# Kernel optimization log

Measured on AMD Instinct MI355X. Metric: run time of the kernel, lower is better.

The kernel has to match this reference:

```python
import jax
import jax.numpy as jnp
from jax import lax

D_MODEL = 2048
BATCH = 16
SEQ = 2048
DEPTH = 4

GRID_W = 64
CTX_LEN = 256
N_MIXERS = 2
N_RWKV = (DEPTH + N_MIXERS - 1) // N_MIXERS
N_MLSTM = DEPTH // N_MIXERS
N_DIRS = 2
NORM_EPS = 1e-6

RWKV_HEAD = 64
RWKV_HEADS = D_MODEL // RWKV_HEAD
DECAY_LORA = 96
ICLR_LORA = 96
VRES_LORA = 64
GATE_LORA = 256
RWKV_GN_EPS = RWKV_HEAD * 1e-5

MLSTM_HEADS = 8
MLSTM_DV = D_MODEL // MLSTM_HEADS
MLSTM_DK = MLSTM_DV // 2
MLSTM_QK = MLSTM_HEADS * MLSTM_DK
MLSTM_V = MLSTM_HEADS * MLSTM_DV
MLSTM_PROJ = 2 * MLSTM_QK + 2 * MLSTM_V + N_DIRS * 2 * MLSTM_HEADS
CHUNK = 64
GATE_CAP = 15.0

D_FF = ((8 * D_MODEL + 767) // 768) * 256


def _rmsnorm(x, g):
    x32 = x.astype(jnp.float32)
    y = x32 * lax.rsqrt(jnp.mean(x32 * x32, axis=-1, keepdims=True) + NORM_EPS)
    return (y * g.astype(jnp.float32)).astype(x.dtype)


def _head_layernorm(y, n_heads, eps):
    shp = y.shape
    y32 = y.astype(jnp.float32).reshape(shp[:-1] + (n_heads, shp[-1] // n_heads))
    mu = jnp.mean(y32, axis=-1, keepdims=True)
    var = jnp.mean(jnp.square(y32 - mu), axis=-1, keepdims=True)
    return ((y32 - mu) * lax.rsqrt(var + eps)).reshape(shp)


def _grid_shift(h):
    b, t, d = h.shape
    rows = t // GRID_W
    q = d // 4
    g = h.reshape(b, rows, GRID_W, d)
    left = jnp.pad(g[:, :, :-1, :q], ((0, 0), (0, 0), (1, 0), (0, 0)))
    right = jnp.pad(g[:, :, 1:, q:2 * q], ((0, 0), (0, 0), (0, 1), (0, 0)))
    up = jnp.pad(g[:, :-1, :, 2 * q:3 * q], ((0, 0), (1, 0), (0, 0), (0, 0)))
    down = jnp.pad(g[:, 1:, :, 3 * q:], ((0, 0), (0, 1), (0, 0), (0, 0)))
    return jnp.concatenate([left, right, up, down], axis=-1).reshape(b, t, d)


def _seq_shift(h):
    half = h.shape[-1] // 2
    prev = jnp.pad(h[:, :-1, :half], ((0, 0), (1, 0), (0, 0)))
    nxt = jnp.pad(h[:, 1:, half:], ((0, 0), (0, 1), (0, 0)))
    return jnp.concatenate([prev, nxt], axis=-1)


def _dwconv_grid(u, w, bias):
    b, t, ch = u.shape
    rows = t // GRID_W
    y = lax.conv_general_dilated(u.reshape(b, rows, GRID_W, ch), w[:, :, None, :].astype(u.dtype),
                                 (1, 1), 'SAME', dimension_numbers=('NHWC', 'HWIO', 'NHWC'),
                                 feature_group_count=ch)
    return y.reshape(b, t, ch) + bias


def _dwconv_seq(u, w, bias):
    ch = u.shape[-1]
    y = lax.conv_general_dilated(u, w[:, None, :].astype(u.dtype), (1,), 'SAME',
                                 dimension_numbers=('NWC', 'WIO', 'NWC'), feature_group_count=ch)
    return y + bias


def _to_dirs(c_fwd, x_fwd, c_bwd, x_bwd):
    fwd = jnp.concatenate([c_fwd, x_fwd], axis=1)
    bwd = jnp.concatenate([jnp.flip(c_bwd, 1), jnp.flip(x_bwd, 1)], axis=1)
    return jnp.stack([fwd, bwd], axis=0)


def _from_dirs(y, l):
    yf, yb = y[0], y[1]
    return (yf[:, :l] + jnp.flip(yb[:, :l], 1), yf[:, l:] + jnp.flip(yb[:, l:], 1))


def _swiglu(h, w_in, w_out):
    u = h @ w_in
    return (jax.nn.silu(u[..., :D_FF]) * u[..., D_FF:]) @ w_out


def _rwkv7_scan(r, decay, k, v, z, b):
    nz, nb, tt, nh, n = r.shape
    tfirst = lambda a: jnp.moveaxis(a, 2, 0).astype(jnp.float32)

    def step(s, inp):
        r_t, w_t, k_t, v_t, z_t, b_t = inp
        sz = jnp.einsum('zbhvk,zbhk->zbhv', s, z_t)
        s = s * w_t[..., None, :] + sz[..., :, None] * b_t[..., None, :] + v_t[..., :, None] * k_t[..., None, :]
        return s, jnp.einsum('zbhvk,zbhk->zbhv', s, r_t)

    s0 = jnp.zeros((nz, nb, nh, n, n), jnp.float32)
    _, y = lax.scan(step, s0, (tfirst(r), tfirst(decay), tfirst(k), tfirst(v), tfirst(z), tfirst(b)))
    return jnp.moveaxis(y, 0, 2)


def _rwkv7_project(h, xx, p, v_first):
    xr, xw, xk, xv, xa, xg = [h + xx * p['mu'][n] for n in range(6)]
    r = xr @ p['w_r']
    k = xk @ p['w_k']
    v = xv @ p['w_v']
    if v_first is not None:
        v = v + (v_first - v) * jax.nn.sigmoid(p['v0'] + (xv @ p['v1']) @ p['v2'])
    w_pre = p['w0'][:, None, None, :] + jnp.einsum(
        'zbtr,zrd->zbtd', jnp.tanh(jnp.einsum('btd,zdr->zbtr', xw, p['w1'])), p['w2'])
    decay = jnp.exp(-jnp.exp(-jax.nn.softplus(-w_pre.astype(jnp.float32)) - 0.5))
    a = jax.nn.sigmoid(p['a0'][:, None, None, :] + jnp.einsum(
        'zbtr,zrd->zbtd', jnp.einsum('btd,zdr->zbtr', xa, p['a1']), p['a2']))
    g = jax.nn.sigmoid(xg @ p['g1']) @ p['g2']
    kk = (k * p['k_k']).astype(jnp.float32).reshape(k.shape[:-1] + (RWKV_HEADS, RWKV_HEAD))
    kk = (kk / jnp.maximum(jnp.linalg.norm(kk, axis=-1, keepdims=True), 1e-12)).reshape(k.shape).astype(k.dtype)
    k_mod = k * (1 + (a - 1) * p['k_a'])
    return r, decay, k_mod, v, -kk, kk * a, g


def _rwkv7_mixer(hx, hc, p, v_first, need_ctx):
    nb, t, d = hx.shape
    l = hc.shape[1]
    vf_c, vf_x = (None, None) if v_first is None else v_first
    rx, dx, kx, vx, zx, bx, gx = _rwkv7_project(hx, _grid_shift(hx) - hx, p, vf_x)
    rc, dc, kc, vc, zc, bc, gc = _rwkv7_project(hc, _seq_shift(hc) - hc, p, vf_c)
    heads = lambda a: a.reshape(a.shape[:-1] + (RWKV_HEADS, RWKV_HEAD))
    shared = lambda u_c, u_x: heads(_to_dirs(u_c, u_x, u_c, u_x))
    split = lambda u_c, u_x: heads(_to_dirs(u_c[0], u_x[0], u_c[1], u_x[1]))
    y = _rwkv7_scan(shared(rc, rx), split(dc, dx), split(kc, kx), shared(vc, vx), shared(zc, zx), split(bc, bx))
    y_c, y_x = _from_dirs(y.reshape(N_DIRS, nb, l + t, d), l)

    def readout(y_s, r, k_mod, v, g):
        yn = _head_layernorm(y_s, RWKV_HEADS, RWKV_GN_EPS) * p['ln_w'] + p['ln_b']
        rk = heads(r[None] * k_mod * p['r_k'].reshape(-1)).sum(-1).sum(0)
        bonus = (rk[..., None] * heads(v)).reshape(v.shape)
        return ((yn + bonus) * g).astype(hx.dtype) @ p['w_o']

    out_x = readout(y_x, rx, kx, vx, gx)
    out_c = readout(y_c, rc, kc, vc, gc) if need_ctx else None
    return out_x, out_c, (vc, vx)


def _mlstm_chunkwise(q, k, v, ig, lf):
    nz, nb, tt, nh, dk = q.shape
    dv = v.shape[-1]
    nc = tt // CHUNK

    def chunks(a):
        a = a.astype(jnp.float32).reshape((nz, nb, nc, CHUNK, nh) + a.shape[4:])
        return jnp.swapaxes(jnp.moveaxis(a, 2, 0), 3, 4)

    causal = jnp.tril(jnp.ones((CHUNK, CHUNK), dtype=bool))

    def step(carry, inp):
        c_st, n_st, m_st = carry
        qc, kc, vc, ic, fc = inp
        bcum = jnp.cumsum(fc, axis=-1)
        log_d = jnp.where(causal, bcum[..., :, None] - bcum[..., None, :] + ic[..., None, :], -jnp.inf)
        log_inter = bcum + m_st[..., None]
        m_t = jnp.maximum(log_inter, jnp.max(log_d, axis=-1))
        s = jnp.einsum('zbhtd,zbhjd->zbhtj', qc, kc) * jnp.exp(log_d - m_t[..., None])
        w_inter = jnp.exp(log_inter - m_t)
        num = w_inter[..., None] * jnp.einsum('zbhtd,zbhde->zbhte', qc, c_st) + jnp.einsum('zbhtj,zbhje->zbhte', s, vc)
        den = w_inter * jnp.einsum('zbhtd,zbhd->zbht', qc, n_st) + jnp.sum(s, axis=-1)
        h_out = num / jnp.maximum(jnp.abs(den), jnp.exp(-m_t))[..., None]
        b_end = bcum[..., -1]
        a_j = b_end[..., None] - bcum + ic
        m_new = jnp.maximum(b_end + m_st, jnp.max(a_j, axis=-1))
        wk = jnp.exp(a_j - m_new[..., None])[..., None] * kc
        dec = jnp.exp(b_end + m_st - m_new)
        c_st = dec[..., None, None] * c_st + jnp.einsum('zbhjd,zbhje->zbhde', wk, vc)
        n_st = dec[..., None] * n_st + jnp.sum(wk, axis=-2)
        return (c_st, n_st, m_new), h_out

    init = (jnp.zeros((nz, nb, nh, dk, dv), jnp.float32), jnp.zeros((nz, nb, nh, dk), jnp.float32),
            jnp.zeros((nz, nb, nh), jnp.float32))
    _, hs = lax.scan(step, init, (chunks(q), chunks(k), chunks(v), chunks(ig), chunks(lf)))
    hs = jnp.moveaxis(jnp.swapaxes(hs, 3, 4), 0, 2)
    return hs.reshape(nz, nb, tt, nh, dv).astype(v.dtype)


def _mlstm_mixer(hx, hc, p, need_ctx):
    nb, t, d = hx.shape
    l = hc.shape[1]

    def project(h, conv):
        u = h @ p['w_in']
        qk = jax.nn.silu(conv(u[..., :2 * MLSTM_QK]))
        v = u[..., 2 * MLSTM_QK:2 * MLSTM_QK + MLSTM_V]
        o = u[..., 2 * MLSTM_QK + MLSTM_V:2 * MLSTM_QK + 2 * MLSTM_V]
        gates = u[..., 2 * MLSTM_QK + 2 * MLSTM_V:].reshape(u.shape[:-1] + (N_DIRS, 2, MLSTM_HEADS)) + p['b_gate']
        gates = GATE_CAP * jnp.tanh(gates.astype(jnp.float32) / GATE_CAP)
        q = qk[..., :MLSTM_QK] * (MLSTM_DK ** -0.5)
        k = qk[..., MLSTM_QK:]
        return q, k, v, o, gates[..., 0, :], jax.nn.log_sigmoid(gates[..., 1, :])

    qx, kx, vx, ox, ix, fx = project(hx, lambda a: _dwconv_grid(a, p['conv_w'], p['conv_b']))
    qc, kc, vc, oc, ic, fc = project(hc, lambda a: _dwconv_seq(a, p['conv_w'][1], p['conv_b']))
    hd = lambda a, dh: a.reshape(a.shape[:-1] + (MLSTM_HEADS, dh))
    q = hd(_to_dirs(qc, qx, qc, qx), MLSTM_DK)
    k = hd(_to_dirs(kc, kx, kc, kx), MLSTM_DK)
    v = hd(_to_dirs(vc, vx, vc, vx), MLSTM_DV)
    ig = _to_dirs(ic[:, :, 0], ix[:, :, 0], ic[:, :, 1], ix[:, :, 1])
    lf = _to_dirs(fc[:, :, 0], fx[:, :, 0], fc[:, :, 1], fx[:, :, 1])
    h = _mlstm_chunkwise(q, k, v, ig, lf).reshape(N_DIRS, nb, l + t, MLSTM_V)
    h_c, h_x = _from_dirs(h, l)

    def readout(h_s, o):
        hn = _head_layernorm(h_s, MLSTM_HEADS, NORM_EPS) * p['norm_w']
        return (hn * jax.nn.sigmoid(o.astype(jnp.float32))).astype(hx.dtype) @ p['w_out']

    out_x = readout(h_x, ox)
    out_c = readout(h_c, oc) if need_ctx else None
    return out_x, out_c


def setup_inputs(seed: int = 0) -> dict:
    key = jax.random.key(seed)
    ks = iter(jax.random.split(key, 64))
    d = D_MODEL
    na, nbl = N_RWKV, N_MLSTM
    nrm = lambda shape, scale: jax.random.normal(next(ks), shape, jnp.float32) * scale
# ... rest of the reference not shown
```

## Files before the change

kernel.hip:

```cpp
#include <hip/hip_runtime.h>
#include <cstdio>
#include <cstdint>

#define LAS __attribute__((address_space(3)))
#define GAS __attribute__((address_space(1)))
typedef unsigned short bf16_t;
typedef short bf16x8 __attribute__((ext_vector_type(8)));
typedef short bf16x4 __attribute__((ext_vector_type(4)));
typedef float f32x4 __attribute__((ext_vector_type(4)));
typedef float f32x2 __attribute__((ext_vector_type(2)));
typedef unsigned u32x4 __attribute__((ext_vector_type(4)));
typedef unsigned u32x2 __attribute__((ext_vector_type(2)));
#define LDS_WAIT() asm volatile("s_waitcnt lgkmcnt(0)" ::: "memory")
#define LDS_BARRIER() asm volatile("s_waitcnt lgkmcnt(0)\n\ts_barrier" ::: "memory")
#define VM_WAIT() asm volatile("s_waitcnt vmcnt(0)" ::: "memory")

constexpr int D = 2048, NB = 16, SEQ = 2048, CTXL = 256, SROW = 2304, T = NB * SROW;
constexpr int NGRP = 2, BG = 8, TG = BG * SROW;
constexpr int DFF = 5632;
constexpr int RH = 32;
constexpr int MH = 8, MDV = 256, MDK = 128, MPROJ = 6176, ULD = 6144;
constexpr int MODLD = 6 * D;
constexpr int NIN = 37;
enum { I_X = 0, I_C, I_CTX, I_CCTX, I_MODW, I_MODB, I_NORMG, I_FINALG, I_MU, I_WR, I_WK, I_WV, I_WO, I_W0, I_W1, I_W2, I_A0, I_A1, I_A2, I_G1, I_G2, I_KK, I_KA, I_RK, I_LNW, I_LNB,
// ... 117 lines not shown
#endif
namespace pg8 {
constexpr int BM = 256, BK = 64, HALF = 128, HTB = HALF * BK * 2  , STAGE_BYTES = 8 * HTB, NXCD = 8, WGM = 8;

__host__ __device__ __forceinline__ int lds_byte(int r, int c) { const int st = (r >> 4) * 2 + (c >> 5), rr = r & 15, cc = c & 31, ob = rr * 64 + cc * 2; return st * 1024 + (ob ^ (((ob >> 9) & 1) << 5)); }
__host__ __device__ __forceinline__ void stage_rc(int b, int& R, int& C) { const int st = b / 1024, sb = b % 1024, swz = sb ^ (((sb >> 9) & 1) << 5); R = (st >> 1) * 16 + swz / 64; C = (st & 1) * 32 + (swz % 64) / 2; }
__host__ __device__ __forceinline__ int perm32(int rho) { const int n = rho >> 4, i = rho & 15; return 8 * (i >> 2) + 4 * n + (i & 3); }

struct Unit { int pm, pn; };
struct Gemm { const bf16_t* A; const bf16_t* Bt; int M, N, K; };

struct StaticOrder {
    int nM, nN, nwg, G, c;
    __host__ __device__ void init(int M, int N, int G_, int c_) { nM = M / BM; nN = N / BM; nwg = nM * nN; G = G_; c = c_; }
    __host__ __device__ bool next(int i, Unit& u) const {
        const long L = (long)i * G + c; if (L >= nwg) return false;
        int wgid = (int)L; { const int q = nwg / NXCD, r = nwg % NXCD, xcd = wgid % NXCD, off = wgid / NXCD; wgid = (xcd < r ? xcd * (q + 1) : r * (q + 1) + (xcd - r) * q) + off; }
        const int nig = WGM * nN, gid = wgid / nig, fm = gid * WGM, gsz = (nM - fm) < WGM ? (nM - fm) : WGM;
        u.pm = fm + ((wgid % nig) % gsz); u.pn = (wgid % nig) / gsz; return true;
    }
    __device__ __forceinline__ void a_ready(const Unit&) const {}
    __device__ __forceinline__ void done(const Unit&) const {}
};
__device__ __forceinline__ unsigned cvt_pk_bf16(float lo, float hi) { unsigned r; asm volatile("v_cvt_pk_bf16_f32 %0, %1, %2" : "=v"(r) : "v"(lo), "v"(hi)); return r; }
template <class Epi, class Sched, bool ALIGN_EPI = false, bool SP2 = false>
__device__ __forceinline__ void gemm_phase(LAS unsigned char* lds, const Gemm g, const Sched& S, const Epi& E) {
    int tid_ = threadIdx.x; asm volatile("" : "+v"(tid_));
    const int tid = tid_, wid = __builtin_amdgcn_readfirstlane(tid >> 6), lane = tid & 63, wr = wid >> 2, wc = wid & 3, fr = lane & 15, fq = lane >> 4;
    const int K = g.K, nt = K / BK;
    unsigned voffA[2], voffB[2];
#pragma unroll
    for (int i = 0; i < 2; ++i) { int R, C; stage_rc(tid * 16 + i * 8192, R, C); const int Rb = Epi::PERM ? ((R & ~31) + perm32(R & 31)) : R;
        voffA[i] = (unsigned)(R * K + C) * 2u; voffB[i] = (unsigned)(Rb * K + C) * 2u; }
    const size_t kstep = (size_t)(BK * 2);
    const size_t hstep = (size_t)HALF * K * 2;
    const size_t tstep = 2 * hstep;
    const unsigned ldsw = (unsigned)wid * 1024u;
    const int aoff = lds_byte(wr * 64 + fr, fq * 8), boff = lds_byte(wc * 32 + fr, fq * 8);
#define PG8_SA(b, h) (((b) * 2 + (h)) * HTB)
#define PG8_SB(b, h) ((4 + (b) * 2 + (h)) * HTB)
#define PG8_STAGE(bufoff, gbase, voff) do { _Pragma("unroll") for (int _i = 0; _i < 2; ++_i) \
        __builtin_amdgcn_global_load_lds((const unsigned*)((const char*)(gbase) + (voff)[_i]), (LAS unsigned*)(lds + (bufoff) + ldsw + _i * 8192), 16, 0, 0); } while (0)
#define PG8_LDA(dst, b, h) do { _Pragma("unroll") for (int m = 0; m < 4; ++m) _Pragma("unroll") for (int k = 0; k < 2; ++k) dst[m][k] = *(const LAS bf16x8*)(lds + PG8_SA(b, h) + aoff + m * 2048 + k * 1024); } while (0)
#define PG8_LDB(dst, b, h) do { _Pragma("unroll") for (int n = 0; n < 2; ++n) _Pragma("unroll") for (int k = 0; k < 2; ++k) dst[n][k] = *(const LAS bf16x8*)(lds + PG8_SB(b, h) + boff + n * 2048 + k * 1024); } while (0)
#define PG8_MMA(ai, bj, At, Bt) do { __builtin_amdgcn_s_setprio(1); _Pragma("unroll") for (int m = 0; m < 4; ++m) _Pragma("unroll") for (int n = 0; n < 2; ++n) _Pragma("unroll") for (int k = 0; k < 2; ++k) \
        acc[ai][bj][m][n] = __builtin_amdgcn_mfma_f32_16x16x32_bf16(Bt[n][k], At[m][k], acc[ai][bj][m][n], 0, 0, 0); __builtin_amdgcn_s_setprio(0); } while (0)
#define PG8_WAIT_V(n) asm volatile("s_waitcnt vmcnt(" #n ")" ::: "memory")
#define PG8_WAIT_L(n) asm volatile("s_waitcnt lgkmcnt(" #n ")" ::: "memory")
#define PG8_BAR __builtin_amdgcn_s_barrier()
#define PG8_SCHED __builtin_amdgcn_sched_barrier(0)
    Unit cur, nxt; int ui = 0;
    if (!S.next(0, cur)) return;
    f32x4 acc[2][2][4][2];
#pragma unroll
    for (int a = 0; a < 2; ++a)
#pragma unroll
        for (int b = 0; b < 2; ++b)
#pragma unroll
            for (int m = 0; m < 4; ++m)
#pragma unroll
                for (int n = 0; n < 2; ++n) acc[a][b][m][n] = (f32x4){0.f, 0.f, 0.f, 0.f};
    bf16x8 At[4][2], B0[2][2], B1[2][2];
    const char* cA = (const char*)g.A + (size_t)cur.pm * tstep; const char* cB = (const char*)g.Bt + (size_t)cur.pn * tstep;
    S.a_ready(cur);
    if constexpr (SP2) {
        PG8_STAGE(PG8_SB(0, 0), cB, voffB); PG8_STAGE(PG8_SB(0, 1), cB + hstep, voffB); PG8_STAGE(PG8_SA(0, 0), cA, voffA); PG8_STAGE(PG8_SA(0, 1), cA + hstep, voffA);
        if (wr == 1) PG8_BAR;
        PG8_WAIT_V(2); PG8_BAR;
        PG8_STAGE(PG8_SB(1, 0), cB + kstep, voffB); PG8_STAGE(PG8_SA(1, 0), cA + kstep, voffA); PG8_STAGE(PG8_SB(1, 1), cB + hstep + kstep, voffB);
        PG8_WAIT_V(6); PG8_BAR;
    } else {
        PG8_STAGE(PG8_SB(0, 0), cB, voffB); PG8_STAGE(PG8_SA(0, 0), cA, voffA); PG8_STAGE(PG8_SB(0, 1), cB + hstep, voffB); PG8_STAGE(PG8_SA(0, 1), cA + hstep, voffA);
        if (wr == 1) PG8_BAR;
        PG8_WAIT_V(4); PG8_BAR;
        PG8_STAGE(PG8_SB(1, 0), cB + kstep, voffB); PG8_STAGE(PG8_SA(1, 0), cA + kstep, voffA); PG8_STAGE(PG8_SB(1, 1), cB + hstep + kstep, voffB);
        PG8_WAIT_V(6); PG8_BAR;
    }
    for (;;) {
        const bool has_next = S.next(ui + 1, nxt);
        const char* nA = has_next ? (const char*)g.A + (size_t)nxt.pm * tstep : cA; const char* nB = has_next ? (const char*)g.Bt + (size_t)nxt.pn * tstep : cB;
#pragma unroll 1
        for (int t = 0; t < nt; t += 2) {
            const bool last = (t == nt - 2);
            const char* a1 = cA + (size_t)(t + 1) * kstep;
            const char* a2 = last ? nA : cA + (size_t)(t + 2) * kstep; const char* b2 = last ? nB : cB + (size_t)(t + 2) * kstep;
            const char* a3 = a2 + kstep; const char* b3 = b2 + kstep;
            if (last && has_next) S.a_ready(nxt);
            if constexpr (SP2) {
            PG8_LDB(B0, 0, 0); PG8_LDB(B1, 0, 1); PG8_SCHED; PG8_LDA(At, 0, 0); PG8_STAGE(PG8_SA(1, 1), a1 + hstep, voffA);
            PG8_WAIT_V(8); PG8_WAIT_L(0); PG8_BAR; PG8_MMA(0, 0, At, B0); PG8_MMA(0, 1, At, B1); PG8_BAR; PG8_SCHED;
            PG8_LDA(At, 0, 1); PG8_STAGE(PG8_SB(0, 0), b2, voffB); PG8_STAGE(PG8_SB(0, 1), b2 + hstep, voffB); PG8_STAGE(PG8_SA(0, 0), a2, voffA);
            PG8_WAIT_V(8); PG8_WAIT_L(0); PG8_BAR; PG8_MMA(1, 0, At, B0); PG8_MMA(1, 1, At, B1); PG8_BAR; PG8_SCHED;
            PG8_LDB(B0, 1, 0); PG8_LDB(B1, 1, 1); PG8_SCHED; PG8_LDA(At, 1, 0); PG8_STAGE(PG8_SA(0, 1), a2 + hstep, voffA);
            PG8_WAIT_V(8); PG8_WAIT_L(0); PG8_BAR; PG8_MMA(0, 0, At, B0); PG8_MMA(0, 1, At, B1); PG8_BAR; PG8_SCHED;
            PG8_LDA(At, 1, 1); PG8_STAGE(PG8_SB(1, 0), b3, voffB); PG8_STAGE(PG8_SB(1, 1), b3 + hstep, voffB); PG8_STAGE(PG8_SA(1, 0), a3, voffA);
            PG8_WAIT_V(8); PG8_WAIT_L(0); PG8_BAR; PG8_MMA(1, 0, At, B0); PG8_MMA(1, 1, At, B1); PG8_BAR; PG8_SCHED;
            } else {
            PG8_LDB(B0, 0, 0); PG8_SCHED; PG8_LDA(At, 0, 0); PG8_STAGE(PG8_SA(1, 1), a1 + hstep, voffA);
            PG8_WAIT_L(8); PG8_BAR; PG8_WAIT_L(0); PG8_MMA(0, 0, At, B0); PG8_BAR; PG8_SCHED;
            PG8_LDB(B1, 0, 1); PG8_STAGE(PG8_SB(0, 0), b2, voffB);
            PG8_BAR; PG8_WAIT_L(0); PG8_MMA(0, 1, At, B1); PG8_BAR;
            PG8_LDA(At, 0, 1); PG8_STAGE(PG8_SA(0, 0), a2, voffA);
            PG8_BAR; PG8_WAIT_L(0); PG8_MMA(1, 0, At, B0); PG8_BAR; PG8_SCHED;
            PG8_STAGE(PG8_SB(0, 1), b2 + hstep, voffB);
            PG8_WAIT_V(6); PG8_BAR; PG8_MMA(1, 1, At, B1); PG8_BAR;
            PG8_LDB(B0, 1, 0); PG8_SCHED; PG8_LDA(At, 1, 0); PG8_STAGE(PG8_SA(0, 1), a2 + hstep, voffA);
            PG8_WAIT_L(8); PG8_BAR; PG8_WAIT_L(0); PG8_MMA(0, 0, At, B0); PG8_BAR; PG8_SCHED;
            PG8_LDB(B1, 1, 1); PG8_STAGE(PG8_SB(1, 0), b3, voffB);
            PG8_BAR; PG8_WAIT_L(0); PG8_MMA(0, 1, At, B1); PG8_BAR;
            PG8_LDA(At, 1, 1); PG8_STAGE(PG8_SA(1, 0), a3, voffA);
            PG8_BAR; PG8_WAIT_L(0); PG8_MMA(1, 0, At, B0); PG8_BAR; PG8_SCHED;
            PG8_STAGE(PG8_SB(1, 1), b3 + hstep, voffB);
            PG8_WAIT_V(6); PG8_BAR; PG8_MMA(1, 1, At, B1); PG8_BAR;
            }
        }
        if constexpr (ALIGN_EPI) { if (wr == 0) PG8_BAR; }
        if constexpr (!Epi::AFTER_DRAIN) { E(acc, cur, wr, wc, fr, fq); S.done(cur); }
        if (!has_next) break;
#pragma unroll
        for (int a = 0; a < 2; ++a)
#pragma unroll
            for (int b = 0; b < 2; ++b)
#pragma unroll
                for (int m = 0; m < 4; ++m)
#pragma unroll
                    for (int n = 0; n < 2; ++n) acc[a][b][m][n] = (f32x4){0.f, 0.f, 0.f, 0.f};
        cur = nxt; cA = nA; cB = nB; ++ui;
        if constexpr (ALIGN_EPI) { if (wr == 1) PG8_BAR; }
    }
    PG8_WAIT_V(0);
    if constexpr (!ALIGN_EPI) { if (wr == 0) PG8_BAR; }
    PG8_BAR;
    if constexpr (Epi::AFTER_DRAIN) { E.fused(acc, cur, wr, wc, fr, fq, lds, wid, lane); S.done(cur); }
#undef PG8_SA
#undef PG8_SB
#undef PG8_STAGE
#undef PG8_LDA
#undef PG8_LDB
#undef PG8_MMA
#undef PG8_WAIT_V
#undef PG8_WAIT_L
#undef PG8_BAR
#undef PG8_SCHED
}
}
namespace pg8 {
typedef const f32x4 (&AccRef)[2][2][4][2];

struct EpiStore {
    static constexpr bool PERM = true, AFTER_DRAIN = false;
    bf16_t* O; int ldc; int act; int split_cols; size_t split_stride; int gate_pn; float* G; const float* bgate;
    __device__ __forceinline__ void operator()(AccRef acc, const Unit& u, int wr, int wc, int fr, int fq) const {
        const int row0 = u.pm * BM + wr * 64 + fr;
        if (u.pn == gate_pn) {
            if (wc == 0) {
#pragma unroll
                for (int n = 0; n < 2; ++n) {
                    const int c0 = 8 * fq + 4 * n;
                    const f32x4 bg = *(const f32x4*)(bgate + c0);
                    const bool isf = (c0 & 8) != 0;
#pragma unroll
                    for (int ai = 0; ai < 2; ++ai)
#pragma unroll
                        for (int m = 0; m < 4; ++m) {
                            f32x4 v = acc[ai][0][m][n] + bg, o;
#pragma unroll
                            for (int j = 0; j < 4; ++j) { const float cpd = 15.0f * tanhf_(v[j] * (1.0f / 15.0f)); const float eu = __expf(-cpd); o[j] = isf ? -(eu < 9.765625e-4f ? eu - 0.5f * eu * eu : __logf(1.0f + eu)) : cpd; }
                            *(f32x4*)(G + (size_t)(row0 + ai * HALF + m * 16) * 32 + c0) = o;
                        }
                }
            }
            return;
        }
        int colt = u.pn * BM; bf16_t* base = O;
        if (split_cols) { const int t = colt / split_cols; base += (size_t)t * split_stride; colt -= t * split_cols; }
        const int col0 = colt + wc * 32 + 8 * fq;
#pragma unroll
        for (int ai = 0; ai < 2; ++ai)
#pragma unroll
            for (int m = 0; m < 4; ++m) { bf16_t* rowp = base + (size_t)(row0 + ai * HALF + m * 16) * ldc + col0;
#pragma unroll
                for (int bj = 0; bj < 2; ++bj) { f32x4 v0 = acc[ai][bj][m][0], v1 = acc[ai][bj][m][1];
                    if (act == 1) {
#pragma unroll
                        for (int j = 0; j < 4; ++j) { v0[j] = tanhf_(v0[j]); v1[j] = tanhf_(v1[j]); } }
                    else if (act == 2) {
#pragma unroll
                        for (int j = 0; j < 4; ++j) { v0[j] = sigmoidf_(v0[j]); v1[j] = sigmoidf_(v1[j]); } }
                    u32x4 w; w.x = cvt_pk_bf16(v0[0], v0[1]); w.y = cvt_pk_bf16(v0[2], v0[3]); w.z = cvt_pk_bf16(v1[0], v1[1]); w.w = cvt_pk_bf16(v1[2], v1[3]);
                    *(u32x4*)(rowp + bj * HALF) = w; } }
    }
};

struct EpiSigAff {
    static constexpr bool PERM = true, AFTER_DRAIN = false;
    bf16_t* O; size_t split_stride; const float* bias; float scale;
    __device__ __forceinline__ void operator()(AccRef acc, const Unit& u, int wr, int wc, int fr, int fq) const {
        const int row0 = u.pm * BM + wr * 64 + fr;
        int colt = u.pn * BM; const int t = colt / D; bf16_t* base = O + (size_t)t * split_stride; colt -= t * D;
        const int col0 = colt + wc * 32 + 8 * fq, bcol0 = u.pn * BM + wc * 32 + 8 * fq;
        f32x4 bv[2][2];
#pragma unroll
        for (int bj = 0; bj < 2; ++bj)
#pragma unroll
            for (int n = 0; n < 2; ++n) bv[bj][n] = *(const f32x4*)(bias + bcol0 + bj * HALF + 4 * n);
#pragma unroll
        for (int ai = 0; ai < 2; ++ai)
#pragma unroll
            for (int m = 0; m < 4; ++m) { bf16_t* rowp = base + (size_t)(row0 + ai * HALF + m * 16) * D + col0;
#pragma unroll
                for (int bj = 0; bj < 2; ++bj) { f32x4 v0 = acc[ai][bj][m][0] + bv[bj][0], v1 = acc[ai][bj][m][1] + bv[bj][1];
#pragma unroll
                    for (int j = 0; j < 4; ++j) { v0[j] = scale * sigmoidf_(v0[j]); v1[j] = scale * sigmoidf_(v1[j]); }
                    u32x4 w; w.x = cvt_pk_bf16(v0[0], v0[1]); w.y = cvt_pk_bf16(v0[2], v0[3]); w.z = cvt_pk_bf16(v1[0], v1[1]); w.w = cvt_pk_bf16(v1[2], v1[3]);
                    *(u32x4*)(rowp + bj * HALF) = w; } }
    }
};

struct EpiVmix {
    static constexpr bool PERM = true, AFTER_DRAIN = false;
    bf16_t* V; const bf16_t* VF; const float* v0;
    __device__ __forceinline__ void operator()(AccRef acc, const Unit& u, int wr, int wc, int fr, int fq) const {
        const int row0 = u.pm * BM + wr * 64 + fr; const int col0 = u.pn * BM + wc * 32 + 8 * fq;
        f32x4 bv[2][2];
#pragma unroll
        for (int bj = 0; bj < 2; ++bj)
#pragma unroll
            for (int n = 0; n < 2; ++n) bv[bj][n] = *(const f32x4*)(v0 + col0 + bj * HALF + 4 * n);
#pragma unroll
        for (int ai = 0; ai < 2; ++ai) {
            u32x4 vvs[4][2], ffs[4][2];
#pragma unroll
            for (int m = 0; m < 4; ++m) { const size_t off = (size_t)(row0 + ai * HALF + m * 16) * D + col0;
#pragma unroll
                for (int bj = 0; bj < 2; ++bj) { vvs[m][bj] = *(const u32x4*)(V + off + bj * HALF); ffs[m][bj] = *(const u32x4*)(VF + off + bj * HALF); } }
            asm volatile("" ::: "memory");
#pragma unroll
            for (int m = 0; m < 4; ++m) { const size_t off = (size_t)(row0 + ai * HALF + m * 16) * D + col0;
#pragma unroll
                for (int bj = 0; bj < 2; ++bj) {
                    const u32x4 vv = vvs[m][bj], ff = ffs[m][bj];
                    const f32x4 a0 = acc[ai][bj][m][0] + bv[bj][0], a1 = acc[ai][bj][m][1] + bv[bj][1];
                    float o[8];
// ... 95 lines not shown
static_assert(sizeof(Args) == NIN * 8 + 8 + 8 + 8, "Args has no padding");

typedef const __attribute__((address_space(4))) Args* CArgs;
__device__ __forceinline__ CArgs opaque_args() { CArgs p = (CArgs)__builtin_amdgcn_kernarg_segment_ptr(); asm volatile("" : "+s"(p)); return p; }
struct Tc { LAS unsigned char* lds; int tid, lane, wave, bid, G, gw, ngw; };
__device__ __forceinline__ Tc mk_tc(LAS unsigned char* lds) { Tc t; int tid = threadIdx.x; asm volatile("" : "+v"(tid)); t.lds = lds; t.tid = tid; t.lane = tid & 63; t.wave = __builtin_amdgcn_readfirstlane(tid >> 6);
    t.bid = blockIdx.x; t.G = gridDim.x; t.gw = t.bid * 8 + t.wave; t.ngw = t.G * 8; return t; }

template <class RM>
__device__ __forceinline__ void tr_item(const float* W, int ldw, bf16_t* WT, int ldk, const RM& rm, LAS float* scr, int kb, int nb, int lane) {
    const int k0 = 64 * kb, n0 = 32 * nb;
    float tmp[32];
#pragma unroll
    for (int i = 0; i < 32; ++i) { const int kk = 2 * i + (lane >> 5); tmp[i] = W[(size_t)(k0 + kk) * ldw + n0 + (lane & 31)]; }
    asm volatile("" ::: "memory");
#pragma unroll
    for (int i = 0; i < 32; ++i) { const int kk = 2 * i + (lane >> 5); scr[kk * 33 + (lane & 31)] = tmp[i]; }
    LDS_WAIT();
    const int c = lane & 7;
#pragma unroll
    for (int j = 0; j < 4; ++j) { const int n = (lane >> 3) + 8 * j; const LAS float* s = scr + (8 * c) * 33 + n;
        u32x4 o; o.x = pk2(s[0 * 33], s[1 * 33]); o.y = pk2(s[2 * 33], s[3 * 33]); o.z = pk2(s[4 * 33], s[5 * 33]); o.w = pk2(s[6 * 33], s[7 * 33]);
        *(u32x4*)(WT + (size_t)rm(n0 + n) * ldk + k0 + 8 * c) = o; }
    LDS_WAIT();
}
struct RmId { __device__ __forceinline__ int operator()(int n) const { return n; } };
struct RmSwiglu { __device__ __forceinline__ int operator()(int n) const { const int up = n >= DFF ? 1 : 0; const int m = n - up * DFF; return 256 * (m >> 7) + 128 * up + (m & 127); } };

template <class RM>
__device__ __forceinline__ void tr_matrix(const Tc& t, const float* W, int K, int N, int ldw, bf16_t* WT, int ldk, const RM& rm) {
    LAS float* scr = (LAS float*)(t.lds + t.wave * 16384);
    const int nkb = K / 64, nnb = N / 32, items = nkb * nnb;
    for (int it = t.gw; it < items; it += t.ngw) tr_item(W, ldw, WT, ldk, rm, scr, it / nnb, it % nnb, t.lane);
}
template <class SRC>
__device__ __forceinline__ void build_small(const Tc& t, bf16_t* dst, int NR, int KC, const SRC& src) {
    const int total = NR * (KC / 8);
    for (int i = t.gw * 64 + t.lane; i < total; i += t.ngw * 64) { const int n = i % NR, ko = i / NR;
        float v[8];
#pragma unroll
        for (int j = 0; j < 8; ++j) v[j] = src(n, 8 * ko + j);
        u32x4 o; o.x = pk2(v[0], v[1]); o.y = pk2(v[2], v[3]); o.z = pk2(v[4], v[5]); o.w = pk2(v[6], v[7]);
        *(u32x4*)(dst + (size_t)n * KC + 8 * ko) = o; }
}

__device__ __forceinline__ void convert_rwkv(const Tc& t, CArgs a, int jl) {
    bf16_t* wm = (bf16_t*)(a->ws + WS_WMIX);
    const size_t dd = (size_t)D * D;
    tr_matrix(t, a->in[I_WR] + jl * dd, D, D, D, (bf16_t*)((char*)wm + WM_R), D, RmId());
    tr_matrix(t, a->in[I_WK] + jl * dd, D, D, D, (bf16_t*)((char*)wm + WM_K), D, RmId());
    tr_matrix(t, a->in[I_WV] + jl * dd, D, D, D, (bf16_t*)((char*)wm + WM_V), D, RmId());
    tr_matrix(t, a->in[I_WO] + jl * dd, D, D, D, (bf16_t*)((char*)wm + WM_O), D, RmId());
    { const float* w1 = a->in[I_W1] + (size_t)jl * 2 * D * 96;
      build_small(t, (bf16_t*)((char*)wm + WM_W1), 256, D, [=](int n, int k) -> float { if (n >= 192) return 0.f; const int z = n >= 96 ? 1 : 0, r = n - 96 * z; return w1[((size_t)z * D + k) * 96 + r]; }); }
    { const float* a1 = a->in[I_A1] + (size_t)jl * 2 * D * 96;
      build_small(t, (bf16_t*)((char*)wm + WM_A1), 256, D, [=](int n, int k) -> float { if (n >= 192) return 0.f; const int z = n >= 96 ? 1 : 0, r = n - 96 * z; return a1[((size_t)z * D + k) * 96 + r]; }); }
    { const float* g1 = a->in[I_G1] + (size_t)jl * D * 256;
      build_small(t, (bf16_t*)((char*)wm + WM_G1), 256, D, [=](int n, int k) -> float { return g1[(size_t)k * 256 + n]; }); }
    if (jl > 0) { const float* v1 = a->in[I_V1] + (size_t)(jl - 1) * D * 64;
      build_small(t, (bf16_t*)((char*)wm + WM_V1), 256, D, [=](int n, int k) -> float { return n < 64 ? v1[(size_t)k * 64 + n] : 0.f; }); }
    { const float* w2 = a->in[I_W2] + (size_t)jl * 2 * 96 * D;
      build_small(t, (bf16_t*)((char*)wm + WM_W2), 2 * D, 256, [=](int n, int k) -> float { const int z = n >= D ? 1 : 0, ch = n - z * D, kk = k - 96 * z; return (kk >= 0 && kk < 96) ? w2[((size_t)z * 96 + kk) * D + ch] : 0.f; }); }
    { const float* a2 = a->in[I_A2] + (size_t)jl * 2 * 96 * D;
      build_small(t, (bf16_t*)((char*)wm + WM_A2), 2 * D, 256, [=](int n, int k) -> float { const int z = n >= D ? 1 : 0, ch = n - z * D, kk = k - 96 * z; return (kk >= 0 && kk < 96) ? a2[((size_t)z * 96 + kk) * D + ch] : 0.f; }); }
    { const float* g2 = a->in[I_G2] + (size_t)jl * 256 * D;
      build_small(t, (bf16_t*)((char*)wm + WM_G2), D, 256, [=](int n, int k) -> float { return g2[(size_t)k * D + n]; }); }
    if (jl > 0) { const float* v2 = a->in[I_V2] + (size_t)(jl - 1) * 64 * D;
      build_small(t, (bf16_t*)((char*)wm + WM_V2), D, 256, [=](int n, int k) -> float { return k < 64 ? v2[(size_t)k * D + n] : 0.f; }); }
}
__device__ __forceinline__ void convert_mlstm(const Tc& t, CArgs a, int jl) {
    bf16_t* win = (bf16_t*)(a->ws + WS_WMIX + WM_MIN); bf16_t* wout = (bf16_t*)(a->ws + WS_WMIX + WM_MOUT);
    tr_matrix(t, a->in[I_MWIN] + (size_t)jl * D * MPROJ, D, MPROJ, MPROJ, win, D, RmId());
    { u32x4* z = (u32x4*)(win + (size_t)MPROJ * D); const int total = (6400 - MPROJ) * D / 8; unsigned zz = 0u; asm volatile("" : "+v"(zz)); const u32x4 zero = {zz, zz, zz, zz};
      for (int i = t.gw * 64 + t.lane; i < total; i += t.ngw * 64) z[i] = zero; }
    tr_matrix(t, a->in[I_MWOUT] + (size_t)jl * D * D, D, D, D, wout, D, RmId());
}
__device__ __forceinline__ void convert_ffn_in(const Tc& t, CArgs a, int layer) {
    tr_matrix(t, a->in[I_FWIN] + (size_t)layer * D * 2 * DFF, D, 2 * DFF, 2 * DFF, (bf16_t*)(a->ws + WS_WFFN + WF_IN), D, RmSwiglu());
}
__device__ __forceinline__ void convert_ffn_out(const Tc& t, CArgs a, int layer) {
    tr_matrix(t, a->in[I_FWOUT] + (size_t)layer * DFF * D, DFF, D, D, (bf16_t*)(a->ws + WS_WFFN + WF_OUT), DFF, RmId());
}
__device__ __forceinline__ bool tail_crew(const Tc& t, int urot0, int nwg, Tc& ts) {
    const int G = t.G, r = nwg % G, c = (t.bid + G - (urot0 % G)) % G;
    ts = t;
    if (r == 0) return true;
    if (c < r) return false;
    ts.bid = c - r; ts.G = G - r; ts.gw = ts.bid * 8 + t.wave; ts.ngw = ts.G * 8; return true;
}

__device__ __forceinline__ void ph_prologue(const Tc& t, CArgs a) {
    LAS float* S = (LAS float*)t.lds;
    { f32x4 cv[17];
#pragma unroll
      for (int b = 0; b < 17; ++b) cv[b] = *(const f32x4*)((b < 16 ? a->in[I_C] + (size_t)b * D : a->in[I_CCTX]) + 4 * t.tid);
      const int k = 4 * t.tid;
#pragma unroll
      for (int b = 0; b < 17; ++b) { const f32x4 s = {siluf_(cv[b][0]), siluf_(cv[b][1]), siluf_(cv[b][2]), siluf_(cv[b][3])};
          *(LAS f32x4*)(S + b * 2056 + (k >> 10) * 1028 + (k & 1023)) = s; } }
    __syncthreads();
    float* mod = (float*)(a->ws + WS_MOD);
    const int col = t.lane & 31, kh = t.lane >> 5;
    for (int it = t.wave * t.G + t.bid; it < 4 * 384; it += t.ngw) { const int layer = it / 384, n0 = 32 * (it % 384);
        const auto wrs = __builtin_amdgcn_make_buffer_rsrc((void*)(a->in[I_MODW] + (size_t)layer * D * MODLD), (short)0, (int)((size_t)D * MODLD * 4), 0x00020000);
        const unsigned voff = (unsigned)(kh * 1024 * MODLD + n0 + col) * 4u;
        const LAS float* Sk = S + kh * 1028;
        f32x2 acc[17];
#pragma unroll
        for (int b = 0; b < 17; ++b) acc[b] = (f32x2){0.f, 0.f};
        float wa[8], wb[8];
#define MOD_LD(dst, k0_) do { _Pragma("unroll") for (int j = 0; j < 8; ++j) dst[j] = __builtin_bit_cast(float, __builtin_amdgcn_raw_buffer_load_b32(wrs, voff, (unsigned)(((k0_) + j) * MODLD * 4), 0)); } while (0)
#define MOD_FMA(src, k0_) do { _Pragma("unroll") for (int j4 = 0; j4 < 2; ++j4) { _Pragma("unroll") for (int b = 0; b < 17; ++b) { const f32x4 s = *(const LAS f32x4*)(Sk + b * 2056 + (k0_) + 4 * j4); \
            acc[b] = acc[b] + (f32x2){s[0], s[1]} * (f32x2){src[4 * j4], src[4 * j4 + 1]} + (f32x2){s[2], s[3]} * (f32x2){src[4 * j4 + 2], src[4 * j4 + 3]}; } asm volatile("" ::: "memory"); } } while (0)
        MOD_LD(wa, 0);
#pragma unroll 1
        for (int k0 = 0; k0 < 1024; k0 += 16) {
            MOD_LD(wb, k0 + 8);
            MOD_FMA(wa, k0);
            if (k0 + 16 < 1024) MOD_LD(wa, k0 + 16);
            MOD_FMA(wb, k0 + 8); }
#undef MOD_LD
// ... 558 lines not shown

__device__ __forceinline__ void final_norm(const Tc& t, CArgs a) {
    const float* xres = (const float*)(a->ws + WS_XRES);
    f32x4 gg[8];
    { const f32x4* gp = (const f32x4*)a->in[I_FINALG] + t.lane;
#pragma unroll
      for (int j = 0; j < 8; ++j) gg[j] = gp[64 * j]; }
    for (int r0 = t.gw; r0 < NB * SEQ; r0 += 2 * t.ngw) {
        f32x4 v[2][8];
#pragma unroll
        for (int k = 0; k < 2; ++k) { const int r = r0 + k * t.ngw < NB * SEQ ? r0 + k * t.ngw : r0; const size_t row = (size_t)(r / SEQ) * SROW + CTXL + (r % SEQ);
            const f32x4* xr = (const f32x4*)(xres + row * D) + t.lane;
#pragma unroll
            for (int j = 0; j < 8; ++j) v[k][j] = xr[64 * j]; }
        asm volatile("" ::: "memory");
#pragma unroll
        for (int k = 0; k < 2; ++k) { const int r = r0 + k * t.ngw; if (r >= NB * SEQ) break;
            float ss = 0.f;
#pragma unroll
            for (int j = 0; j < 8; ++j) ss += (v[k][j].x * v[k][j].x + v[k][j].y * v[k][j].y) + (v[k][j].z * v[k][j].z + v[k][j].w * v[k][j].w);
            const float rstd = rsqrtf(wave_sum_dpp(ss) * (1.0f / D) + 1e-6f);
            f32x4* o = (f32x4*)(a->out + (size_t)r * D) + t.lane;
#pragma unroll
            for (int j = 0; j < 8; ++j) o[64 * j] = v[k][j] * rstd * gg[j]; }
        asm volatile("" ::: "memory");
    }
}
constexpr int NU_FULL = (T / 256) * (D / 256), NU_SKIP = (T / 9 * 8 / 256) * (D / 256);
constexpr int NSEG = 1 + 2 * (12 + 1 + 3) + 2 * (6 + 3) + 1;

__global__ void __launch_bounds__(512, 2) hybrid_fwd(Args args) {
    extern __shared__ __attribute__((aligned(16))) unsigned char lds_raw[];
    LAS unsigned char* const lds = (LAS unsigned char*)lds_raw;
    volatile LAS unsigned* MISC = (volatile LAS unsigned*)(lds + LDSCTL_OFF);
    if (threadIdx.x < 64) MISC[threadIdx.x] = 0u;
    __syncthreads();
    const int lo = args.ph_lo, hi = args.ph_hi;
    const bool fused = (hi - lo) > 1;
    unsigned* barw = (unsigned*)(args.ws + WS_CTL) + 4096;
    XcdBarrier bar; bar.bar = barw; bar.x = 0; bar.st = MISC + 8;
    if (fused) bar = xcd_barrier_post(barw, MISC + 8);
    int seg = 0;
    int urot = 0;
#define ACTIVE (seg >= lo && seg < hi)
#define PH_BEGIN const Tc t = mk_tc(lds); const CArgs a = opaque_args(); unsigned char* const act = a->ws + WS_ACT; (void)act; (void)t;
#define SEAM() do { if (fused && seg >= lo && seg + 1 < hi) xcd_barrier(bar); ++seg; } while (0)

    if (ACTIVE) { PH_BEGIN ph_prologue(t, a); }
    SEAM();
    for (int layer = 0; layer < 4; ++layer) {
        const int jl = layer >> 1;
        if ((layer & 1) == 0) {
            for (int g = 0; g < NGRP; ++g) {
                if (ACTIVE) { PH_BEGIN if (g == 0 && layer == 0) convert_rwkv(t, a, 0);
                    norm_rows<true>(t, a, layer, 0, g * TG, TG, act + AR_H, layer == 0); }
                SEAM();
                if (ACTIVE) { PH_BEGIN r2_mix(t, a, jl); }
                SEAM();
                if (ACTIVE) {
                    PH_BEGIN const bf16_t* wm = (const bf16_t*)(a->ws + WS_WMIX);
                    bf16_t* vdst = (layer == 0) ? (bf16_t*)(a->ws + WS_VF) + (size_t)g * TG * D : (bf16_t*)(act + AR_V);
                    const bf16_t* mix[6];
#pragma unroll
                    for (int m = 0; m < 6; ++m) mix[m] = (const bf16_t*)(act + AR_MIX + (size_t)m * SLOT);
                    for (int q = 0; q < 7; ++q) {
                        if (q == 6 && jl == 0) break;
                        const bf16_t* A = q == 0 ? mix[0] : q == 1 ? mix[2] : q == 2 ? mix[3] : q == 3 ? mix[1] : q == 4 ? mix[4] : q == 5 ? mix[5] : mix[3];
                        const size_t wo = q == 0 ? WM_R : q == 1 ? WM_K : q == 2 ? WM_V : q == 3 ? WM_W1 : q == 4 ? WM_A1 : q == 5 ? WM_G1 : WM_V1;
                        bf16_t* O = q == 0 ? (bf16_t*)(act + AR_R) : q == 1 ? (bf16_t*)(act + AR_K) : q == 2 ? vdst : (bf16_t*)(act + AR_LORA + (size_t)(q - 3) * 9 * MiB);
                        const int N = q < 3 ? D : 256; const int actf = q == 3 ? 1 : q == 5 ? 2 : 0;
                        pg8::EpiStore E{O, N, actf, 0, 0, -1, nullptr, nullptr};
                        run_gemm(t.lds, A, (const bf16_t*)((const char*)wm + wo), TG, N, D, E, urot);
                    }
                }
                SEAM();
                if (ACTIVE) {
                    PH_BEGIN const bf16_t* wm = (const bf16_t*)(a->ws + WS_WMIX);
                    const bf16_t* lora = (const bf16_t*)(act + AR_LORA);
                    for (int q = 0; q < 2; ++q) {
                        pg8::EpiSigAff E{(bf16_t*)(act + AR_MIX + (size_t)(2 * q) * SLOT), (size_t)TG * D, a->in[q == 0 ? I_W0 : I_A0] + (size_t)jl * 2 * D, q == 0 ? -0.6065306597126334f : 1.0f};
                        run_gemm(t.lds, lora + (size_t)q * TG * 256, (const bf16_t*)((const char*)wm + (q == 0 ? WM_W2 : WM_A2)), TG, 2 * D, 256, E, urot);
                    }
                    { pg8::EpiStore E{(bf16_t*)(act + AR_MIX + 4 * SLOT), D, 0, 0, 0, -1, nullptr, nullptr};
                      run_gemm(t.lds, lora + (size_t)2 * TG * 256, (const bf16_t*)((const char*)wm + WM_G2), TG, D, 256, E, urot); }
                    if (jl > 0) { pg8::EpiVmix E{(bf16_t*)(act + AR_V), (const bf16_t*)(a->ws + WS_VF) + (size_t)g * TG * D, a->in[I_V0] + (size_t)(jl - 1) * D};
                      run_gemm(t.lds, lora + (size_t)3 * TG * 256, (const bf16_t*)((const char*)wm + WM_V2), TG, D, 256, E, urot); }
                }
                SEAM();
                if (ACTIVE) { PH_BEGIN r5_scan(t, a, jl, layer, g); }
                SEAM();
                if (ACTIVE) { PH_BEGIN r6_readout(t, a, jl, layer, g); }
                SEAM();
            }
            if (ACTIVE) { PH_BEGIN pg8::EpiResid E{(float*)(a->ws + WS_XRES), (const float*)(a->ws + WS_MOD) + (size_t)layer * 17 * MODLD + 2 * D, 0, layer == 0 ? a->in[I_X] : nullptr, a->in[I_CTX]};
                run_gemm(t.lds, (const bf16_t*)(act + AR_AO), (const bf16_t*)(a->ws + WS_WMIX + WM_O), T, D, D, E, urot);
                { const Tc t2 = mk_tc(lds); const CArgs a2 = opaque_args(); Tc ts; if (tail_crew(t2, urot - NU_FULL, NU_FULL, ts)) { __syncthreads(); convert_ffn_out(ts, a2, layer); if (layer == 0) convert_ffn_in(ts, a2, 0); } } }
            SEAM();
        } else {
            if (ACTIVE) { PH_BEGIN norm_rows<true>(t, a, layer, 0, 0, T, act + AM_HB); }
            SEAM();
            if (ACTIVE) { PH_BEGIN const bf16_t* win = (const bf16_t*)(a->ws + WS_WMIX + WM_MIN); float* Gp = (float*)(act + AM_G); const float* bg = a->in[I_BGATE] + (size_t)jl * 32;
                if (layer == 3) {
                    { pg8::EpiStore E{(bf16_t*)(act + AM_U), ULD, 0, 0, 0, -1, nullptr, nullptr};
                      run_gemm(t.lds, (const bf16_t*)(act + AM_HB), win, T, 4096, D, E, urot); }
                    { pg8::EpiStore E{(bf16_t*)(act + AM_U) + 4096, ULD, 0, 0, 0, 8, Gp, bg};
                      run_gemm<pg8::EpiStore, true>(t.lds, (const bf16_t*)(act + AM_HB), win + (size_t)4096 * D, T, 2304, D, E, urot); }
                    { pg8::EpiStore E{(bf16_t*)(act + AM_U), ULD, 0, 0, 0, 0, Gp, bg};
                      run_gemm_ctx(t.lds, (const bf16_t*)(act + AM_HB), win + (size_t)6144 * D, T, 256, D, E, urot); }
                } else { pg8::EpiStore E{(bf16_t*)(act + AM_U), ULD, 0, 0, 0, 24, Gp, bg};
                    run_gemm(t.lds, (const bf16_t*)(act + AM_HB), win, T, 6400, D, E, urot); } }
            SEAM();
            if (ACTIVE) { PH_BEGIN m3_conv(t, a, jl); }
            SEAM();
            if (ACTIVE) { PH_BEGIN m4_scan(t, a, layer == 3); }
            SEAM();
            if (ACTIVE) { PH_BEGIN m5_readout(t, a, jl, layer == 3); }
            SEAM();
            if (ACTIVE) { PH_BEGIN pg8::EpiResid E{(float*)(a->ws + WS_XRES), (const float*)(a->ws + WS_MOD) + (size_t)layer * 17 * MODLD + 2 * D, 0, nullptr, nullptr};
                if (layer == 3) run_gemm<pg8::EpiResid, true>(t.lds, (const bf16_t*)(act + AM_QK), (const bf16_t*)(a->ws + WS_WMIX + WM_MOUT), T, D, D, E, urot);
                else run_gemm(t.lds, (const bf16_t*)(act + AM_QK), (const bf16_t*)(a->ws + WS_WMIX + WM_MOUT), T, D, D, E, urot);
                { const Tc t2 = mk_tc(lds); const CArgs a2 = opaque_args(); Tc ts; const int nu = layer == 3 ? NU_SKIP : NU_FULL; if (tail_crew(t2, urot - nu, nu, ts)) { __syncthreads(); convert_ffn_out(ts, a2, layer); } } }
            SEAM();
        }
        if (ACTIVE) { PH_BEGIN if (layer == 3) norm_rows<true>(t, a, layer, 1, 0, NB * SEQ, act + AF_H2, false, true); else norm_rows<true>(t, a, layer, 1, 0, T, act + AF_H2); }
        SEAM();
        if (ACTIVE) { PH_BEGIN pg8::EpiSwiglu E{(bf16_t*)(act + AF_U)};
            if (layer == 3) run_gemm<pg8::EpiSwiglu, true>(t.lds, (const bf16_t*)(act + AF_H2), (const bf16_t*)(a->ws + WS_WFFN + WF_IN), T, 2 * DFF, D, E, urot);
            else run_gemm(t.lds, (const bf16_t*)(act + AF_H2), (const bf16_t*)(a->ws + WS_WFFN + WF_IN), T, 2 * DFF, D, E, urot); }
        SEAM();
        if (ACTIVE) { PH_BEGIN pg8::EpiResid E{(float*)(a->ws + WS_XRES), (const float*)(a->ws + WS_MOD) + (size_t)layer * 17 * MODLD + 5 * D, 0, nullptr, nullptr};
            if (layer == 3) run_gemm<pg8::EpiResid, true>(t.lds, (const bf16_t*)(act + AF_U), (const bf16_t*)(a->ws + WS_WFFN + WF_OUT), T, D, DFF, E, urot);
            else run_gemm(t.lds, (const bf16_t*)(act + AF_U), (const bf16_t*)(a->ws + WS_WFFN + WF_OUT), T, D, DFF, E, urot);
            if (layer < 3) { const Tc t2 = mk_tc(lds); const CArgs a2 = opaque_args(); Tc ts; if (tail_crew(t2, urot - NU_FULL, NU_FULL, ts)) { __syncthreads();
                if (layer & 1) convert_rwkv(ts, a2, (layer + 1) >> 1); else convert_mlstm(ts, a2, (layer + 1) >> 1);
                convert_ffn_in(ts, a2, layer + 1); } } }
        SEAM();
    }
    if (ACTIVE) { PH_BEGIN final_norm(t, a); }
#undef ACTIVE
#undef SEAM
#undef PH_BEGIN
}

#ifndef MK_MULTI
// ... 27 lines not shown
```

Measured before the change: 18.04 ms.

## Split RWKV LoRA up-projections into K=128 halves and fuse second-group norm

The decay/ICLR LoRA weights are rebuilt as two 128-wide blocks instead of one 256-wide block with zero padding. The up-projection GEMMs now run per half with K=128, and the v-residual GEMM also uses K=128, which removes multiplications against padded zeros. To support this, the down-projection epilogue gains a split-stride store mode. The second group's rmsnorm is moved into the readout phase of group 0, so one global seam per layer disappears. The accumulator zeroing now goes through an opaque register, likely to control codegen. The cost is more GEMM launches, each with a smaller K, and somewhat more complex indexing.

```diff
diff --git a/kernel.hip b/kernel.hip
--- a/kernel.hip
+++ b/kernel.hip
@@ -193,6 +193,7 @@
     Unit cur, nxt; int ui = 0;
     if (!S.next(0, cur)) return;
     f32x4 acc[2][2][4][2];
+    float zf_ = 0.f; asm volatile("" : "+v"(zf_));
 #pragma unroll
     for (int a = 0; a < 2; ++a)
 #pragma unroll
@@ -200,7 +201,7 @@
 #pragma unroll
             for (int m = 0; m < 4; ++m)
 #pragma unroll
-                for (int n = 0; n < 2; ++n) acc[a][b][m][n] = (f32x4){0.f, 0.f, 0.f, 0.f};
+                for (int n = 0; n < 2; ++n) acc[a][b][m][n] = (f32x4){zf_, zf_, zf_, zf_};
     bf16x8 At[4][2], B0[2][2], B1[2][2];
     const char* cA = (const char*)g.A + (size_t)cur.pm * tstep; const char* cB = (const char*)g.Bt + (size_t)cur.pn * tstep;
     S.a_ready(cur);
@@ -258,6 +259,7 @@
         if constexpr (ALIGN_EPI) { if (wr == 0) PG8_BAR; }
         if constexpr (!Epi::AFTER_DRAIN) { E(acc, cur, wr, wc, fr, fq); S.done(cur); }
         if (!has_next) break;
+        zf_ = 0.f; asm volatile("" : "+v"(zf_));
 #pragma unroll
         for (int a = 0; a < 2; ++a)
 #pragma unroll
@@ -265,7 +267,7 @@
 #pragma unroll
                 for (int m = 0; m < 4; ++m)
 #pragma unroll
-                    for (int n = 0; n < 2; ++n) acc[a][b][m][n] = (f32x4){0.f, 0.f, 0.f, 0.f};
+                    for (int n = 0; n < 2; ++n) acc[a][b][m][n] = (f32x4){zf_, zf_, zf_, zf_};
         cur = nxt; cA = nA; cB = nB; ++ui;
         if constexpr (ALIGN_EPI) { if (wr == 1) PG8_BAR; }
     }
@@ -314,7 +316,8 @@
             return;
         }
         int colt = u.pn * BM; bf16_t* base = O;
-        if (split_cols) { const int t = colt / split_cols; base += (size_t)t * split_stride; colt -= t * split_cols; }
+        const size_t hs = split_cols < 0 ? split_stride : (size_t)HALF;
+        if (split_cols > 0) { const int t = colt / split_cols; base += (size_t)t * split_stride; colt -= t * split_cols; }
         const int col0 = colt + wc * 32 + 8 * fq;
 #pragma unroll
         for (int ai = 0; ai < 2; ++ai)
@@ -329,7 +332,7 @@
 #pragma unroll
                         for (int j = 0; j < 4; ++j) { v0[j] = sigmoidf_(v0[j]); v1[j] = sigmoidf_(v1[j]); } }
                     u32x4 w; w.x = cvt_pk_bf16(v0[0], v0[1]); w.y = cvt_pk_bf16(v0[2], v0[3]); w.z = cvt_pk_bf16(v1[0], v1[1]); w.w = cvt_pk_bf16(v1[2], v1[3]);
-                    *(u32x4*)(rowp + bj * HALF) = w; } }
+                    *(u32x4*)(rowp + bj * hs) = w; } }
     }
 };
 
@@ -531,21 +534,21 @@
     tr_matrix(t, a->in[I_WV] + jl * dd, D, D, D, (bf16_t*)((char*)wm + WM_V), D, RmId());
     tr_matrix(t, a->in[I_WO] + jl * dd, D, D, D, (bf16_t*)((char*)wm + WM_O), D, RmId());
     { const float* w1 = a->in[I_W1] + (size_t)jl * 2 * D * 96;
-      build_small(t, (bf16_t*)((char*)wm + WM_W1), 256, D, [=](int n, int k) -> float { if (n >= 192) return 0.f; const int z = n >= 96 ? 1 : 0, r = n - 96 * z; return w1[((size_t)z * D + k) * 96 + r]; }); }
+      build_small(t, (bf16_t*)((char*)wm + WM_W1), 256, D, [=](int n, int k) -> float { const int z = n >> 7, r = n & 127; if (r >= 96) return 0.f; return w1[((size_t)z * D + k) * 96 + r]; }); }
     { const float* a1 = a->in[I_A1] + (size_t)jl * 2 * D * 96;
-      build_small(t, (bf16_t*)((char*)wm + WM_A1), 256, D, [=](int n, int k) -> float { if (n >= 192) return 0.f; const int z = n >= 96 ? 1 : 0, r = n - 96 * z; return a1[((size_t)z * D + k) * 96 + r]; }); }
+      build_small(t, (bf16_t*)((char*)wm + WM_A1), 256, D, [=](int n, int k) -> float { const int z = n >> 7, r = n & 127; if (r >= 96) return 0.f; return a1[((size_t)z * D + k) * 96 + r]; }); }
     { const float* g1 = a->in[I_G1] + (size_t)jl * D * 256;
       build_small(t, (bf16_t*)((char*)wm + WM_G1), 256, D, [=](int n, int k) -> float { return g1[(size_t)k * 256 + n]; }); }
     if (jl > 0) { const float* v1 = a->in[I_V1] + (size_t)(jl - 1) * D * 64;
       build_small(t, (bf16_t*)((char*)wm + WM_V1), 256, D, [=](int n, int k) -> float { return n < 64 ? v1[(size_t)k * 64 + n] : 0.f; }); }
     { const float* w2 = a->in[I_W2] + (size_t)jl * 2 * 96 * D;
-      build_small(t, (bf16_t*)((char*)wm + WM_W2), 2 * D, 256, [=](int n, int k) -> float { const int z = n >= D ? 1 : 0, ch = n - z * D, kk = k - 96 * z; return (kk >= 0 && kk < 96) ? w2[((size_t)z * 96 + kk) * D + ch] : 0.f; }); }
+      build_small(t, (bf16_t*)((char*)wm + WM_W2), 2 * D, 128, [=](int n, int k) -> float { const int z = n >= D ? 1 : 0, ch = n - z * D; return k < 96 ? w2[((size_t)z * 96 + k) * D + ch] : 0.f; }); }
     { const float* a2 = a->in[I_A2] + (size_t)jl * 2 * 96 * D;
-      build_small(t, (bf16_t*)((char*)wm + WM_A2), 2 * D, 256, [=](int n, int k) -> float { const int z = n >= D ? 1 : 0, ch = n - z * D, kk = k - 96 * z; return (kk >= 0 && kk < 96) ? a2[((size_t)z * 96 + kk) * D + ch] : 0.f; }); }
+      build_small(t, (bf16_t*)((char*)wm + WM_A2), 2 * D, 128, [=](int n, int k) -> float { const int z = n >= D ? 1 : 0, ch = n - z * D; return k < 96 ? a2[((size_t)z * 96 + k) * D + ch] : 0.f; }); }
     { const float* g2 = a->in[I_G2] + (size_t)jl * 256 * D;
       build_small(t, (bf16_t*)((char*)wm + WM_G2), D, 256, [=](int n, int k) -> float { return g2[(size_t)k * D + n]; }); }
     if (jl > 0) { const float* v2 = a->in[I_V2] + (size_t)(jl - 1) * 64 * D;
-      build_small(t, (bf16_t*)((char*)wm + WM_V2), D, 256, [=](int n, int k) -> float { return k < 64 ? v2[(size_t)k * D + n] : 0.f; }); }
+      build_small(t, (bf16_t*)((char*)wm + WM_V2), D, 128, [=](int n, int k) -> float { return k < 64 ? v2[(size_t)k * D + n] : 0.f; }); }
 }
 __device__ __forceinline__ void convert_mlstm(const Tc& t, CArgs a, int jl) {
     bf16_t* win = (bf16_t*)(a->ws + WS_WMIX + WM_MIN); bf16_t* wout = (bf16_t*)(a->ws + WS_WMIX + WM_MOUT);
@@ -1210,9 +1213,10 @@
         const int jl = layer >> 1;
         if ((layer & 1) == 0) {
             for (int g = 0; g < NGRP; ++g) {
-                if (ACTIVE) { PH_BEGIN if (g == 0 && layer == 0) convert_rwkv(t, a, 0);
-                    norm_rows<true>(t, a, layer, 0, g * TG, TG, act + AR_H, layer == 0); }
-                SEAM();
+                if (g == 0) {
+                if (ACTIVE) { PH_BEGIN if (layer == 0) convert_rwkv(t, a, 0);
+                    norm_rows<true>(t, a, layer, 0, 0, TG, act + AR_H, layer == 0); }
+                SEAM(); }
                 if (ACTIVE) { PH_BEGIN r2_mix(t, a, jl); }
                 SEAM();
                 if (ACTIVE) {
@@ -1227,7 +1231,7 @@
                         const size_t wo = q == 0 ? WM_R : q == 1 ? WM_K : q == 2 ? WM_V : q == 3 ? WM_W1 : q == 4 ? WM_A1 : q == 5 ? WM_G1 : WM_V1;
                         bf16_t* O = q == 0 ? (bf16_t*)(act + AR_R) : q == 1 ? (bf16_t*)(act + AR_K) : q == 2 ? vdst : (bf16_t*)(act + AR_LORA + (size_t)(q - 3) * 9 * MiB);
                         const int N = q < 3 ? D : 256; const int actf = q == 3 ? 1 : q == 5 ? 2 : 0;
-                        pg8::EpiStore E{O, N, actf, 0, 0, -1, nullptr, nullptr};
+                        pg8::EpiStore E{O, (q == 3 || q == 4 || q == 6) ? 128 : N, actf, (q == 3 || q == 4 || q == 6) ? -1 : 0, (size_t)TG * 128, -1, nullptr, nullptr};
                         run_gemm(t.lds, A, (const bf16_t*)((const char*)wm + wo), TG, N, D, E, urot);
                     }
                 }
@@ -1235,19 +1239,22 @@
                 if (ACTIVE) {
                     PH_BEGIN const bf16_t* wm = (const bf16_t*)(a->ws + WS_WMIX);
                     const bf16_t* lora = (const bf16_t*)(act + AR_LORA);
-                    for (int q = 0; q < 2; ++q) {
-                        pg8::EpiSigAff E{(bf16_t*)(act + AR_MIX + (size_t)(2 * q) * SLOT), (size_t)TG * D, a->in[q == 0 ? I_W0 : I_A0] + (size_t)jl * 2 * D, q == 0 ? -0.6065306597126334f : 1.0f};
-                        run_gemm(t.lds, lora + (size_t)q * TG * 256, (const bf16_t*)((const char*)wm + (q == 0 ? WM_W2 : WM_A2)), TG, 2 * D, 256, E, urot);
+                    int k128 = 128; asm volatile("" : "+s"(k128));
+#pragma unroll 1
+                    for (int qz = 0; qz < 4; ++qz) { const int q = qz >> 1, z = qz & 1;
+                        pg8::EpiSigAff E{(bf16_t*)(act + AR_MIX + (size_t)(2 * q) * SLOT) + (size_t)z * TG * D, (size_t)TG * D, a->in[q == 0 ? I_W0 : I_A0] + (size_t)jl * 2 * D + (size_t)z * D, q == 0 ? -0.6065306597126334f : 1.0f};
+                        run_gemm(t.lds, lora + (size_t)q * TG * 256 + (size_t)z * TG * 128, (const bf16_t*)((const char*)wm + (q == 0 ? WM_W2 : WM_A2)) + (size_t)z * D * 128, TG, D, k128, E, urot);
                     }
                     { pg8::EpiStore E{(bf16_t*)(act + AR_MIX + 4 * SLOT), D, 0, 0, 0, -1, nullptr, nullptr};
                       run_gemm(t.lds, lora + (size_t)2 * TG * 256, (const bf16_t*)((const char*)wm + WM_G2), TG, D, 256, E, urot); }
                     if (jl > 0) { pg8::EpiVmix E{(bf16_t*)(act + AR_V), (const bf16_t*)(a->ws + WS_VF) + (size_t)g * TG * D, a->in[I_V0] + (size_t)(jl - 1) * D};
-                      run_gemm(t.lds, lora + (size_t)3 * TG * 256, (const bf16_t*)((const char*)wm + WM_V2), TG, D, 256, E, urot); }
+                      run_gemm(t.lds, lora + (size_t)3 * TG * 256, (const bf16_t*)((const char*)wm + WM_V2), TG, D, k128, E, urot); }
                 }
                 SEAM();
                 if (ACTIVE) { PH_BEGIN r5_scan(t, a, jl, layer, g); }
                 SEAM();
-                if (ACTIVE) { PH_BEGIN r6_readout(t, a, jl, layer, g); }
+                if (ACTIVE) { PH_BEGIN r6_readout(t, a, jl, layer, g);
+                    if (g == 0) { const Tc t2 = mk_tc(lds); const CArgs a2 = opaque_args(); norm_rows<true>(t2, a2, layer, 0, TG, TG, a2->ws + WS_ACT + AR_H, layer == 0); } }
                 SEAM();
             }
             if (ACTIVE) { PH_BEGIN pg8::EpiResid E{(float*)(a->ws + WS_XRES), (const float*)(a->ws + WS_MOD) + (size_t)layer * 17 * MODLD + 2 * D, 0, layer == 0 ? a->in[I_X] : nullptr, a->in[I_CTX]};
```

Measured after the change: 17.95 ms (median of 2 runs). About the same (-0.5%).
